# Kernel tuning notes

Measured on AMD Instinct MI355X. Metric: run time of the kernel, lower is better.

## Reference

```python
import math
import jax
import jax.numpy as jnp
from jax import lax

D_MODEL = 2048
BATCH = 4
SEQ = 2048
DEPTH = 1
DEC_BATCH = 128
DEC_SEQ = 4
PAST_LEN = 16384

MIX_A = D_MODEL // 2
MIX_B = D_MODEL - MIX_A
GDN_HEADS = 8
GDN_DK = MIX_A // GDN_HEADS
GDN_DV = MIX_A // GDN_HEADS
QK_W = GDN_HEADS * GDN_DK
QKV_W = 2 * QK_W + GDN_HEADS * GDN_DV
CONV_W = 4
CHUNK = 64
POOL_WINDOWS = (2, 4, 8, 16)
POOL_GROUPS = len(POOL_WINDOWS)
POOL_CH = MIX_B // POOL_GROUPS
POOL_BUF = max(POOL_WINDOWS) - 1
N_MEM = 256
X_HEADS = 4
X_HEAD_DIM = D_MODEL // X_HEADS
EPS = 1e-6
COL_ZA = QKV_W
COL_A = COL_ZA + GDN_HEADS * GDN_DV
COL_B = COL_A + GDN_HEADS
COL_U = COL_B + GDN_HEADS
COL_ZB = COL_U + MIX_B
IN_COLS = COL_ZB + MIX_B


def rmsnorm(x, g):
    xf = x.astype(jnp.float32)
    y = xf * lax.rsqrt(jnp.mean(xf * xf, axis=-1, keepdims=True) + EPS) * g.astype(jnp.float32)
    return y.astype(x.dtype)


def l2norm(x):
    xf = x.astype(jnp.float32)
    return xf * lax.rsqrt(jnp.sum(xf * xf, axis=-1, keepdims=True) + EPS)


def short_conv(x, buf, w):
    t_len = x.shape[1]
    ext = jnp.concatenate([buf.astype(x.dtype), x], axis=1)
    y = sum(ext[:, j:j + t_len] * w[j] for j in range(CONV_W))
    return jax.nn.silu(y), ext[:, ext.shape[1] - (CONV_W - 1):]


def gated_delta_rule(q, k, v, g, beta, s0, chunk):
    bsz, t_len, n_h, _ = q.shape
    dv = v.shape[-1]
    n_c = t_len // chunk

    def blocks(a):
        a = a.astype(jnp.float32).reshape((bsz, n_c, chunk, n_h) + a.shape[3:])
        return jnp.moveaxis(a, (1, 3), (0, 2))

    qc, kc, vc, bc = blocks(q), blocks(k), blocks(v), blocks(beta)
    gc = jnp.cumsum(blocks(g), axis=-1)
    kb = kc * bc[..., None]
    vb = vc * bc[..., None]
    idx = jnp.arange(chunk)
    incl = idx[:, None] >= idx[None, :]
    strict = idx[:, None] > idx[None, :]
    diff = gc[..., :, None] - gc[..., None, :]
    decay_incl = jnp.exp(jnp.where(incl, diff, -jnp.inf))
    decay_strict = jnp.where(strict, decay_incl, 0.0)
    low = jnp.einsum('nbhik,nbhjk->nbhij', kb, kc) * decay_strict
    eye = jnp.eye(chunk, dtype=jnp.float32)
    t_inv = lax.linalg.triangular_solve(low + eye, jnp.broadcast_to(eye, low.shape),
                                        left_side=True, lower=True, unit_diagonal=True)
    u = jnp.einsum('nbhij,nbhjv->nbhiv', t_inv, vb)
    w = jnp.einsum('nbhij,nbhjk->nbhik', t_inv, kb * jnp.exp(gc)[..., None])
    a_intra = jnp.einsum('nbhik,nbhjk->nbhij', qc, kc) * decay_incl

    def step(s, xs):
        q_, k_, u_, w_, g_, a_ = xs
        v_new = u_ - jnp.einsum('bhck,bhkv->bhcv', w_, s)
        o = (jnp.einsum('bhck,bhkv->bhcv', q_ * jnp.exp(g_)[..., None], s)
             + jnp.einsum('bhij,bhjv->bhiv', a_, v_new))
        g_last = g_[..., -1]
        k_dec = k_ * jnp.exp(g_last[..., None] - g_)[..., None]
        s = s * jnp.exp(g_last)[..., None, None] + jnp.einsum('bhck,bhcv->bhkv', k_dec, v_new)
        return s, o

    s_fin, o = lax.scan(step, s0.astype(jnp.float32), (qc, kc, u, w, gc, a_intra))
    o = jnp.moveaxis(o, (0, 2), (1, 3)).reshape(bsz, t_len, n_h, dv)
    return o, s_fin


def multiscale_pool(u, buf, pos0, pool_w, pool_scale):
    bsz, t_len, c = u.shape
    ext = jnp.concatenate([buf.astype(u.dtype), u], axis=1)
    cs = jnp.cumsum(ext.astype(jnp.float32), axis=1)
    cs = jnp.concatenate([jnp.zeros((bsz, 1, c), jnp.float32), cs], axis=1)
    pos = pos0 + jnp.arange(t_len)
    outs = []
    for gi, win in enumerate(POOL_WINDOWS):
        sl = slice(gi * POOL_CH, (gi + 1) * POOL_CH)
        hi = cs[:, POOL_BUF + 1:POOL_BUF + 1 + t_len, sl]
        lo = cs[:, POOL_BUF + 1 - win:POOL_BUF + 1 - win + t_len, sl]
        cnt = jnp.minimum(win, pos + 1).astype(jnp.float32)[None, :, None]
        d = (hi - lo) / cnt - u[:, :, sl].astype(jnp.float32)
        outs.append(jnp.einsum('btc,cd->btd', d.astype(u.dtype), pool_w[gi]))
    y = jnp.concatenate(outs, axis=-1) * pool_scale
    return y, ext[:, ext.shape[1] - POOL_BUF:]


def memory_kv(mem, norm_mem, w_ck, w_cv):
    bsz, n_mem, _ = mem.shape
    hm = rmsnorm(mem, norm_mem)
    mk = (hm @ w_ck).reshape(bsz, n_mem, X_HEADS, X_HEAD_DIM)
    mv = (hm @ w_cv).reshape(bsz, n_mem, X_HEADS, X_HEAD_DIM)
    return mk, mv


def hybrid_layer(x, mem_k, mem_v, s0, conv_buf, pool_buf, pos0, chunk,
                 norm_mix, w_in, conv_w, a_log, dt_bias, gdn_norm, pool_w, pool_scale, w_out,
                 norm_cross, w_cq, w_co):
    bsz, t_len, _ = x.shape
    h = rmsnorm(x, norm_mix)
    proj = h @ w_in
    qkv, conv_new = short_conv(proj[..., :QKV_W], conv_buf, conv_w)
    q = l2norm(qkv[..., :QK_W].reshape(bsz, t_len, GDN_HEADS, GDN_DK)) * (GDN_DK ** -0.5)
    k = l2norm(qkv[..., QK_W:2 * QK_W].reshape(bsz, t_len, GDN_HEADS, GDN_DK))
    v = qkv[..., 2 * QK_W:].reshape(bsz, t_len, GDN_HEADS, GDN_DV)
    z_a = proj[..., COL_ZA:COL_A].reshape(bsz, t_len, GDN_HEADS, GDN_DV)
    beta = jax.nn.sigmoid(proj[..., COL_B:COL_U].astype(jnp.float32))
    g = -jnp.exp(a_log.astype(jnp.float32)) * jax.nn.softplus(
        proj[..., COL_A:COL_B].astype(jnp.float32) + dt_bias.astype(jnp.float32))
    o, s_new = gated_delta_rule(q, k, v, g, beta, s0, chunk)
    o_a = (rmsnorm(o.astype(x.dtype), gdn_norm) * jax.nn.silu(z_a)).reshape(bsz, t_len, MIX_A)
    pooled, pool_new = multiscale_pool(proj[..., COL_U:COL_ZB], pool_buf, pos0, pool_w, pool_scale)
    o_b = pooled * jax.nn.silu(proj[..., COL_ZB:])
    x = x + jnp.concatenate([o_a, o_b], axis=-1) @ w_out
    h2 = rmsnorm(x, norm_cross)
    qx = (h2 @ w_cq).reshape(bsz, t_len, X_HEADS, X_HEAD_DIM)
    scores = jnp.einsum('bthd,bmhd->bhtm', qx, mem_k).astype(jnp.float32) * (X_HEAD_DIM ** -0.5)
    probs = jax.nn.softmax(scores, axis=-1).astype(x.dtype)
    ctx = jnp.einsum('bhtm,bmhd->bthd', probs, mem_v).reshape(bsz, t_len, D_MODEL)
    x = x + ctx @ w_co
    return x, s_new, conv_new, pool_new


def setup_inputs(seed: int = 0) -> dict:
    key = jax.random.key(seed)
    ks = jax.random.split(key, 26)
    f32 = jnp.float32
    n_l = DEPTH

    def nrm(k, shape, scale):
        return jax.random.normal(k, shape, f32) * scale

    def gain(k, shape):
        return 1.0 + 0.02 * jax.random.normal(k, shape, f32)

    dt = jnp.exp(jax.random.uniform(ks[11], (n_l, GDN_HEADS), f32, math.log(1e-3), math.log(1e-1)))
    dt_bias = dt + jnp.log(-jnp.expm1(-dt))
    a_log = jnp.log(jax.random.uniform(ks[12], (n_l, GDN_HEADS), f32, 1.0, 16.0))
    return {
        "x_prompt": nrm(ks[0], (BATCH, SEQ, D_MODEL), 1.0),
        "x_sample": nrm(ks[1], (DEC_BATCH, DEC_SEQ, D_MODEL), 1.0),
        "mem_prompt": nrm(ks[2], (BATCH, N_MEM, D_MODEL), 1.0),
        "cache_mem_k": nrm(ks[3], (n_l, DEC_BATCH, N_MEM, X_HEADS, X_HEAD_DIM), 1.0),
        "cache_mem_v": nrm(ks[4], (n_l, DEC_BATCH, N_MEM, X_HEADS, X_HEAD_DIM), 1.0),
        "state_delta": nrm(ks[5], (n_l, DEC_BATCH, GDN_HEADS, GDN_DK, GDN_DV), 0.1),
        "state_conv": nrm(ks[6], (n_l, DEC_BATCH, CONV_W - 1, QKV_W), 1.0),
        "state_pool": nrm(ks[7], (n_l, DEC_BATCH, POOL_BUF, MIX_B), 1.0),
        "norm_mix": gain(ks[8], (n_l, D_MODEL)),
        "w_in": nrm(ks[9], (n_l, D_MODEL, IN_COLS), D_MODEL ** -0.5),
        "conv_w": nrm(ks[10], (n_l, CONV_W, QKV_W), CONV_W ** -0.5),
        "a_log": a_log,
        "dt_bias": dt_bias,
        "gdn_norm": gain(ks[13], (n_l, GDN_DV)),
        "pool_w": nrm(ks[14], (n_l, POOL_GROUPS, POOL_CH, POOL_CH), POOL_CH ** -0.5),
        "pool_scale": gain(ks[15], (n_l, MIX_B)),
        "w_out": nrm(ks[16], (n_l, D_MODEL, D_MODEL), D_MODEL ** -0.5),
        "norm_mem": gain(ks[17], (n_l, D_MODEL)),
        "norm_cross": gain(ks[18], (n_l, D_MODEL)),
        "w_cq": nrm(ks[19], (n_l, D_MODEL, D_MODEL), D_MODEL ** -0.5),
        "w_ck": nrm(ks[20], (n_l, D_MODEL, D_MODEL), D_MODEL ** -0.5),
        "w_cv": nrm(ks[21], (n_l, D_MODEL, D_MODEL), D_MODEL ** -0.5),
        "w_co": nrm(ks[22], (n_l, D_MODEL, D_MODEL), D_MODEL ** -0.5),
        "norm_final": gain(ks[23], (D_MODEL,)),
    }


def reference(x_prompt, x_sample, mem_prompt, cache_mem_k, cache_mem_v, state_delta, state_conv,
              state_pool, norm_mix, w_in, conv_w, a_log, dt_bias, gdn_norm, pool_w, pool_scale,
              w_out, norm_mem, norm_cross, w_cq, w_ck, w_cv, w_co, norm_final):
    xp, xs = x_prompt, x_sample
    bp, tp, _ = xp.shape
    ts = xs.shape[1]
    chunk_p = min(CHUNK, tp)
    mk_l, mv_l, dp_l, cp_l, pp_l, ds_l, cs_l, ps_l = [], [], [], [], [], [], [], []
    for l in range(DEPTH):
        lw = dict(norm_mix=norm_mix[l], w_in=w_in[l], conv_w=conv_w[l], a_log=a_log[l],
                  dt_bias=dt_bias[l], gdn_norm=gdn_norm[l], pool_w=pool_w[l],
                  pool_scale=pool_scale[l], w_out=w_out[l], norm_cross=norm_cross[l],
                  w_cq=w_cq[l], w_co=w_co[l])
        mk_p, mv_p = memory_kv(mem_prompt, norm_mem[l], w_ck[l], w_cv[l])
        xp, d_p, c_p, p_p = hybrid_layer(
            xp, mk_p, mv_p,
            jnp.zeros((bp, GDN_HEADS, GDN_DK, GDN_DV), jnp.float32),
            jnp.zeros((bp, CONV_W - 1, QKV_W), xp.dtype),
            jnp.zeros((bp, POOL_BUF, MIX_B), xp.dtype),
            0, chunk_p, **lw)
        xs, d_s, c_s, p_s = hybrid_layer(
            xs, cache_mem_k[l], cache_mem_v[l], state_delta[l], state_conv[l], state_pool[l],
            PAST_LEN, ts, **lw)
        mk_l.append(mk_p); mv_l.append(mv_p); dp_l.append(d_p); cp_l.append(c_p); pp_l.append(p_p)
        ds_l.append(d_s); cs_l.append(c_s); ps_l.append(p_s)
    y_prompt = rmsnorm(xp, norm_final)
    y_sample = rmsnorm(xs, norm_final)
    return (y_prompt, y_sample, jnp.stack(mk_l), jnp.stack(mv_l), jnp.stack(dp_l), jnp.stack(cp_l),
            jnp.stack(pp_l), jnp.stack(ds_l), jnp.stack(cs_l), jnp.stack(ps_l))
```

## Files before the change

### kernel.hip

```cpp
#include <hip/hip_runtime.h>
#include <hip/hip_cooperative_groups.h>
#include <cstdio>
#include <cstdint>

typedef unsigned short bf16_t;
typedef short bf16x8 __attribute__((ext_vector_type(8)));
typedef float f32x4 __attribute__((ext_vector_type(4)));
#define DEV __device__ __forceinline__
#define LAS __attribute__((address_space(3)))

constexpr int D = 2048, TP = 8192, TS = 512, TT = 8704, SEQ = 2048, NB = 4, SB = 128;
constexpr int NPJ = 6144;
constexpr int C_ZA = 3072, C_U = 4096, C_ZB = 5120;
constexpr int NWIN = 6272;
constexpr float EPS = 1e-6f;
constexpr int LDB = 2112, LDP = 1088, LDM = 288;

constexpr size_t O_YP = 0, O_YS = 16777216, O_MK = 17825792, O_MV = 19922944, O_DP = 22020096, O_CP = 22544384,
                 O_PP = 22581248, O_DS = 22642688, O_CS = 39419904, O_PS = 40599552;

constexpr size_t al256(size_t x) { return (x + 255) & ~(size_t)255; }
constexpr size_t WS_BAR = 0;
constexpr size_t WS_WIN = 16384;
constexpr size_t WS_WOUT = WS_WIN + (size_t)NWIN * LDB * 2;
// ... 414 lines not shown
#pragma unroll
            for (int e = 0; e < 8; ++e) {
                float a = 0.f;
#pragma unroll
                for (int j = 0; j < 4; ++j) {
                    const uint4 u = raw[r + j];
                    const unsigned wd = (e < 2 ? u.x : (e < 4 ? u.y : (e < 6 ? u.z : u.w)));
                    const float xv = (e & 1) ? bfhi(wd) : bflo(wd);
                    a += w[j][e] * xv;
                }
                y[e] = silu_f(a); ss += y[e] * y[e];
            }
            if (mat < 2) {
                ss += __shfl_xor(ss, 1); ss += __shfl_xor(ss, 2); ss += __shfl_xor(ss, 4); ss += __shfl_xor(ss, 8);
                float inv = rsqrtf(ss + EPS); if (mat == 0) inv *= 0.08838834764831845f;
#pragma unroll
                for (int e = 0; e < 8; ++e) y[e] *= inv;
            }
            uint4 o; o.x = cvt_pk_bf16(y[0], y[1]); o.y = cvt_pk_bf16(y[2], y[3]); o.z = cvt_pk_bf16(y[4], y[5]); o.w = cvt_pk_bf16(y[6], y[7]);
            *(uint4*)(dst + (tl0 + r) * QS + cv * 8) = o;
        }
    }
    __syncthreads();
    {
        const float glast = gcs[63];
        if (tid == 0) *gE = __expf(glast);
#pragma unroll
        for (int i = 0; i < 4; ++i) {
            const int ci = tid + 256 * i, t = ci >> 4, cc = (ci & 15) * 8;
            const uint4 u = *(const uint4*)(qs + t * QS + cc);
            const float e = __expf(gcs[t]);
            uint4 o; o.x = cvt_pk_bf16(bflo(u.x) * e, bfhi(u.x) * e); o.y = cvt_pk_bf16(bflo(u.y) * e, bfhi(u.y) * e);
            o.z = cvt_pk_bf16(bflo(u.z) * e, bfhi(u.z) * e); o.w = cvt_pk_bf16(bflo(u.w) * e, bfhi(u.w) * e);
            *(uint4*)(gQ + t * 128 + cc) = o;
        }
        const float dk = __expf(glast - gcs[lane]);
#pragma unroll 8
        for (int i = 0; i < 32; ++i) { const int d = wid * 32 + i; gKT[d * 64 + lane] = f2bf(bf2f(ks[lane * QS + d]) * dk); }
    }
    f32x4 kk[4], qk[4];
    {
        const int fr = lane & 15, fq = lane >> 4, it = wid;
        bf16x8 kfi[4], qfi[4];
#pragma unroll
        for (int s = 0; s < 4; ++s) { kfi[s] = *(const bf16x8*)(ks + (it * 16 + fr) * QS + s * 32 + fq * 8); qfi[s] = *(const bf16x8*)(qs + (it * 16 + fr) * QS + s * 32 + fq * 8); }
#pragma unroll
        for (int jt = 0; jt < 4; ++jt) {
            kk[jt] = (f32x4){0.f, 0.f, 0.f, 0.f}; qk[jt] = (f32x4){0.f, 0.f, 0.f, 0.f};
#pragma unroll
            for (int s = 0; s < 4; ++s) {
                const bf16x8 kfj = *(const bf16x8*)(ks + (jt * 16 + fr) * QS + s * 32 + fq * 8);
                kk[jt] = __builtin_amdgcn_mfma_f32_16x16x32_bf16(kfi[s], kfj, kk[jt], 0, 0, 0);
                qk[jt] = __builtin_amdgcn_mfma_f32_16x16x32_bf16(kfj, qfi[s], qk[jt], 0, 0, 0);
            }
        }
    }
    __syncthreads();
    {
        const int fr = lane & 15, fq = lane >> 4, it = wid;
#pragma unroll
        for (int jt = 0; jt < 4; ++jt) {
            const int j = jt * 16 + fr; const float gj = gcs[j];
            f32x4 lv;
#pragma unroll
            for (int e = 0; e < 4; ++e) { const int i = it * 16 + fq * 4 + e; lv[e] = (i > j) ? bts[i] * kk[jt][e] * __expf(gcs[i] - gj) : 0.f; }
            *(f32x4*)(lowT + j * 68 + it * 16 + fq * 4) = lv;
            const int i2 = it * 16 + fr; const float gi = gcs[i2];
            f32x4 av;
#pragma unroll
            for (int e = 0; e < 4; ++e) { const int j2 = jt * 16 + fq * 4 + e; av[e] = (i2 >= j2) ? qk[jt][e] * __expf(gi - gcs[j2]) : 0.f; }
            store_bf4(gA + i2 * 64 + jt * 16 + fq * 4, av);
        }
    }
    __syncthreads();
    {
        const int cc = tid & 127; const bool isw = tid >= 128;
        bf16_t* src = isw ? ks : vs;
#pragma unroll 1
        for (int ib = 0; ib < 4; ++ib) {
            f32x2_t acc[8];
#pragma unroll
            for (int r = 0; r < 16; ++r) { const int j = ib * 16 + r; float f = bts[j]; if (isw) f *= __expf(gcs[j]); acc[r >> 1][r & 1] = f * bf2f(src[j * QS + cc]); }
            const float* lrow = lowT + ib * 16;
#pragma unroll 4
            for (int j = 0; j < ib * 16; ++j) {
                const float xj = -bf2f(src[j * QS + cc]); const f32x2_t nx = {xj, xj};
                const f32x4 l0 = *(const f32x4*)(lrow + j * 68), l1 = *(const f32x4*)(lrow + j * 68 + 4), l2 = *(const f32x4*)(lrow + j * 68 + 8), l3 = *(const f32x4*)(lrow + j * 68 + 12);
                acc[0] += (f32x2_t){l0[0], l0[1]} * nx; acc[1] += (f32x2_t){l0[2], l0[3]} * nx; acc[2] += (f32x2_t){l1[0], l1[1]} * nx; acc[3] += (f32x2_t){l1[2], l1[3]} * nx;
                acc[4] += (f32x2_t){l2[0], l2[1]} * nx; acc[5] += (f32x2_t){l2[2], l2[3]} * nx; acc[6] += (f32x2_t){l3[0], l3[1]} * nx; acc[7] += (f32x2_t){l3[2], l3[3]} * nx;
            }
#pragma unroll
            for (int r2 = 0; r2 < 15; ++r2) {
                asm volatile("" ::: "memory");
                const float xj = -acc[r2 >> 1][r2 & 1]; const f32x2_t nx = {xj, xj};
                const float* lp = lrow + (ib * 16 + r2) * 68;
#pragma unroll
                for (int q = (r2 + 1) >> 2; q < 4; ++q) {
                    const f32x4 l = *(const f32x4*)(lp + q * 4);
                    acc[2 * q] += (f32x2_t){l[0], l[1]} * nx; acc[2 * q + 1] += (f32x2_t){l[2], l[3]} * nx;
                }
            }
#pragma unroll
            for (int r = 0; r < 16; ++r) {
                const int j = ib * 16 + r; const float xv = acc[r >> 1][r & 1]; const bf16_t xb = f2bf(xv);
                src[j * QS + cc] = xb;
                if (isw) gW[j * 128 + cc] = xb; else gU[j * 128 + cc] = xv;
            }
        }
    }
    __syncthreads();
}

#define LDS_BARRIER() do { asm volatile("s_waitcnt lgkmcnt(0)" ::: "memory"); __builtin_amdgcn_s_barrier(); asm volatile("" ::: "memory"); } while (0)
DEV void gdn_scan_item(const Params& p, int item, unsigned char* lds) {
    int tid = threadIdx.x & 255; asm volatile("" : "+v"(tid)); const int lane = tid & 63, w = tid >> 6, fr = lane & 15, fq = lane >> 4;
    const int s = item & 7, bh = item >> 3;
    const int b = bh >> 3, h = bh & 7;
    bf16_t* ST = (bf16_t*)lds;
    bf16_t* VT = ST + 16 * QS;
    const bf16_t* gW = (const bf16_t*)(p.ws + WS_GW) + (size_t)bh * 32 * 8192;
    const bf16_t* gQ = (const bf16_t*)(p.ws + WS_GQ) + (size_t)bh * 32 * 8192;
    const bf16_t* gKT = (const bf16_t*)(p.ws + WS_GKT) + (size_t)bh * 32 * 8192;
    const bf16_t* gA = (const bf16_t*)(p.ws + WS_GA) + (size_t)bh * 32 * 4096;
    const float* gU = (const float*)(p.ws + WS_GU) + (size_t)bh * 32 * 8192;
    const float* gE = (const float*)(p.ws + WS_GE) + bh * 32;
    float* obuf = (float*)(p.ws + WS_O);
    f32x4 S0 = {0.f, 0.f, 0.f, 0.f}, S1 = {0.f, 0.f, 0.f, 0.f};
    for (int i = tid; i < 16 * QS / 2; i += 256) ((unsigned*)ST)[i] = 0u;
    bf16x8 fw[4], fqg[4], fa[2], fk0[2], fk1[2]; f32x4 uu; float eg;
#define SCAN_LOAD(ch) do { \
        const bf16_t* W_ = gW + (size_t)(ch) * 8192 + (w * 16 + fr) * 128 + fq * 8; const bf16_t* Q_ = gQ + (size_t)(ch) * 8192 + (w * 16 + fr) * 128 + fq * 8; \
        _Pragma("unroll") for (int k_ = 0; k_ < 4; ++k_) { fw[k_] = *(const bf16x8*)(W_ + k_ * 32); fqg[k_] = *(const bf16x8*)(Q_ + k_ * 32); } \
        const bf16_t* A_ = gA + (size_t)(ch) * 4096 + (w * 16 + fr) * 64 + fq * 8; fa[0] = *(const bf16x8*)(A_); fa[1] = *(const bf16x8*)(A_ + 32); \
        const bf16_t* K_ = gKT + (size_t)(ch) * 8192 + (w * 32 + fr) * 64 + fq * 8; fk0[0] = *(const bf16x8*)(K_); fk0[1] = *(const bf16x8*)(K_ + 32); \
        fk1[0] = *(const bf16x8*)(K_ + 16 * 64); fk1[1] = *(const bf16x8*)(K_ + 16 * 64 + 32); \
        const float* U_ = gU + (size_t)(ch) * 8192 + (w * 16 + fq * 4) * 128 + s * 16 + fr; uu[0] = U_[0]; uu[1] = U_[128]; uu[2] = U_[256]; uu[3] = U_[384]; \
        eg = gE[ch]; } while (0)
    SCAN_LOAD(0);
    __syncthreads();
    for (int ch = 0; ch < 32; ++ch) {
        bf16x8 cw[4], cq[4], ca[2], ck0[2], ck1[2]; f32x4 cu = uu; const float ceg = eg;
#pragma unroll
        for (int k = 0; k < 4; ++k) { cw[k] = fw[k]; cq[k] = fqg[k]; }
        ca[0] = fa[0]; ca[1] = fa[1]; ck0[0] = fk0[0]; ck0[1] = fk0[1]; ck1[0] = fk1[0]; ck1[1] = fk1[1];
        if (ch + 1 < 32) SCAN_LOAD(ch + 1);
        f32x4 ws_ = {0.f, 0.f, 0.f, 0.f}, oo = {0.f, 0.f, 0.f, 0.f};
#pragma unroll
        for (int k = 0; k < 4; ++k) {
            const bf16x8 sf = *(const bf16x8*)(ST + fr * QS + k * 32 + fq * 8);
            ws_ = __builtin_amdgcn_mfma_f32_16x16x32_bf16(cw[k], sf, ws_, 0, 0, 0);
            oo = __builtin_amdgcn_mfma_f32_16x16x32_bf16(cq[k], sf, oo, 0, 0, 0);
        }
        const f32x4 vn = cu - ws_;
        store_bf4(VT + fr * 72 + w * 16 + fq * 4, vn);
        LDS_BARRIER();
        const bf16x8 v0 = *(const bf16x8*)(VT + fr * 72 + fq * 8), v1 = *(const bf16x8*)(VT + fr * 72 + 32 + fq * 8);
        oo = __builtin_amdgcn_mfma_f32_16x16x32_bf16(ca[0], v0, oo, 0, 0, 0);
        oo = __builtin_amdgcn_mfma_f32_16x16x32_bf16(ca[1], v1, oo, 0, 0, 0);
        S0 = S0 * ceg; S1 = S1 * ceg;
        S0 = __builtin_amdgcn_mfma_f32_16x16x32_bf16(ck0[0], v0, S0, 0, 0, 0);
        S0 = __builtin_amdgcn_mfma_f32_16x16x32_bf16(ck0[1], v1, S0, 0, 0, 0);
        S1 = __builtin_amdgcn_mfma_f32_16x16x32_bf16(ck1[0], v0, S1, 0, 0, 0);
        S1 = __builtin_amdgcn_mfma_f32_16x16x32_bf16(ck1[1], v1, S1, 0, 0, 0);
        store_bf4(ST + fr * QS + w * 32 + fq * 4, S0);
        store_bf4(ST + fr * QS + w * 32 + 16 + fq * 4, S1);
        {
            float* op = obuf + (size_t)(b * SEQ + ch * 64 + w * 16 + fq * 4) * 1024 + h * 128 + s * 16 + fr;
            op[0] = oo[0]; op[1024] = oo[1]; op[2048] = oo[2]; op[3072] = oo[3];
        }
        LDS_BARRIER();
    }
#undef SCAN_LOAD
    {
        float* dp = p.out + O_DP + ((size_t)bh * 128 + w * 32 + fq * 4) * 128 + s * 16 + fr;
#pragma unroll
        for (int e = 0; e < 4; ++e) { dp[e * 128] = S0[e]; dp[(16 + e) * 128] = S1[e]; }
    }
    __syncthreads();
}

DEV void gdn_sample_item(const Params& p, int item, unsigned char* lds) {
    int tid = threadIdx.x & 255; asm volatile("" : "+v"(tid)); const int lane = tid & 63, wid = tid >> 6;
    const int sb = item >> 3, h = item & 7, half = tid >> 7, c = tid & 127;
    const int r0 = TP + sb * 4;
    const bf16_t* proj = (const bf16_t*)(p.ws + WS_PROJ);
    const float* ab = (const float*)(p.ws + WS_AB);
    float* ksh = (float*)lds;
    float* qsh = ksh + 512;
    float* red = qsh + 512;
    float* red2 = red + 32;
    float* part = red2 + 32;
    float* opart = part + 1024;
    float qv[4], kv[4], vv[4];
#pragma unroll
    for (int m = 0; m < 3; ++m) {
        const int col = m * 1024 + h * 128 + c;
        float x[7], wj[4];
#pragma unroll
        for (int j = 0; j < 3; ++j) x[j] = p.in[6][((size_t)sb * 3 + j) * 3072 + col];
#pragma unroll
        for (int t = 0; t < 4; ++t) x[3 + t] = bf2f(proj[(size_t)(r0 + t) * NPJ + col]);
#pragma unroll
        for (int j = 0; j < 4; ++j) wj[j] = p.in[10][j * 3072 + col];
#pragma unroll
        for (int t = 0; t < 4; ++t) {
// ... 200 lines not shown
#endif
#ifndef REP5
#define REP5 1
#endif
#ifndef REP6
#define REP6 1
#endif
#ifndef REP7
#define REP7 1
#endif
#ifndef REP8
#define REP8 1
#endif
#ifndef REP9
#define REP9 1
#endif
#ifndef REP10
#define REP10 1
#endif
#ifndef REP11
#define REP11 1
#endif
#ifndef REP12
#define REP12 1
#endif
#ifndef NLAUNCH
#define NLAUNCH 1
#endif
#define GRID_BAR() do { if (NLAUNCH == 1) xcd_barrier(bar); } while (0)
#define IN_PH(k) (p.ph_lo <= (k) && (k) < p.ph_hi)
__global__ void __launch_bounds__(512) hymba_fwd(Params p) {
    __shared__ __attribute__((aligned(16))) unsigned char lds[131072];
    __shared__ uint4 xb_words;
    int tid = threadIdx.x; asm volatile("" : "+v"(tid)); const int lane = tid & 63, wid = tid >> 6;
    const int vb = __builtin_amdgcn_readfirstlane(tid >> 8);
    unsigned char* vlds = lds + vb * 65536;
    const int G = gridDim.x, bid = blockIdx.x, VG = 2 * G, vbid = 2 * bid + vb;
    if (tid == 0) xb_words = make_uint4(0u, 0u, 0u, 0u);
    __syncthreads();
    XcdBarrier bar; bar.bar = (unsigned*)(p.ws + WS_BAR); bar.x = 0; bar.st = (volatile LAS unsigned*)&xb_words;
    if (NLAUNCH == 1) bar = xcd_barrier_post((unsigned*)(p.ws + WS_BAR), (volatile LAS unsigned*)&xb_words);
    unsigned char* ws = p.ws;
    bf16_t* Wt_in = (bf16_t*)(ws + WS_WIN); bf16_t* Wt_out = (bf16_t*)(ws + WS_WOUT); bf16_t* Wt_cq = (bf16_t*)(ws + WS_WCQ); bf16_t* Wt_co = (bf16_t*)(ws + WS_WCO);
    bf16_t* Wt_ckv = (bf16_t*)(ws + WS_WCKV); bf16_t* Wt_pool = (bf16_t*)(ws + WS_WPOOL);
    bf16_t* hbuf = (bf16_t*)(ws + WS_H); bf16_t* hm = (bf16_t*)(ws + WS_HM); bf16_t* proj = (bf16_t*)(ws + WS_PROJ); float* ab = (float*)(ws + WS_AB);
    bf16_t* mkb = (bf16_t*)(ws + WS_MKB); bf16_t* mvt = (bf16_t*)(ws + WS_MVT); bf16_t* dpl = (bf16_t*)(ws + WS_DPL); bf16_t* mix = (bf16_t*)(ws + WS_MIX);
    bf16_t* x1 = (bf16_t*)(ws + WS_X1); bf16_t* qx = (bf16_t*)(ws + WS_QX); float* sc = (float*)(ws + WS_SC); bf16_t* pb = (bf16_t*)(ws + WS_PB);
    bf16_t* ctx = (bf16_t*)(ws + WS_CTX); bf16_t* x2 = (bf16_t*)(ws + WS_X2); float* obuf = (float*)(ws + WS_O);
#define VLOOP(t, N) for (int t##0_ = 2 * bid, t = min(t##0_ + vb, (N) - 1); t##0_ < (N); t##0_ += VG, t = min(t##0_ + vb, (N) - 1))

    if (IN_PH(0)) {
        const int NT_IN = 98 * 16, NT_SQ = 32 * 16;
        const int total = NT_IN + 5 * NT_SQ + 32;
        VLOOP(t, total) {
            if (t < NT_IN) { const int nt = t >> 4, kt = t & 15; transpose_tile(p.in[9], 6160, nt * 64, true, kt * 128, Wt_in + (size_t)nt * 64 * LDB, LDB, (float*)vlds); }
            else if (t < NT_IN + 5 * NT_SQ) {
                const int u = t - NT_IN, j = u >> 9, v = u & 511, nt = v >> 4, kt = v & 15;
                const float* src = p.in[j == 0 ? 16 : (j == 1 ? 19 : (j == 2 ? 22 : (j == 3 ? 20 : 21)))];
                bf16_t* dst = j == 0 ? Wt_out : (j == 1 ? Wt_cq : (j == 2 ? Wt_co : (j == 3 ? Wt_ckv : Wt_ckv + (size_t)D * LDB)));
                transpose_tile(src, D, nt * 64, false, kt * 128, dst + (size_t)nt * 64 * LDB, LDB, (float*)vlds);
            } else {
                const int u = t - NT_IN - 5 * NT_SQ, g = u >> 3, v = u & 7, nt = v >> 1, kt = v & 1;
                transpose_tile(p.in[14] + (size_t)g * 65536, 256, nt * 64, false, kt * 128, Wt_pool + ((size_t)g * 256 + nt * 64) * LDM, LDM, (float*)vlds);
            }
        }
        for (int r = bid * 8 + wid; r < TT + 1024; r += G * 8) {
            if (r < TP) rmsnorm_row_bf16(p.in[0] + (size_t)r * D, p.in[8], hbuf + (size_t)r * LDB, lane);
            else if (r < TT) rmsnorm_row_bf16(p.in[1] + (size_t)(r - TP) * D, p.in[8], hbuf + (size_t)r * LDB, lane);
            else rmsnorm_row_bf16(p.in[2] + (size_t)(r - TT) * D, p.in[17], hm + (size_t)(r - TT) * LDB, lane);
        }
    }
    GRID_BAR();
    if (IN_PH(1)) {
        for (int t = bid; t < 32 * 24; t += G) { int nt, mt; tile_map(t, 32, 24, mt, nt);
            EpiProj e{mt * 256, nt * 256, proj, ab, p.out};
            gemm256_tile(hbuf + (size_t)mt * 256 * LDB, LDB, Wt_in + (size_t)nt * 256 * LDB, LDB, D, lds, e);
        }
        VLOOP(t, 4 * 48 + 256) {
            if (t < 192) { const int mt = t & 3, nt = t >> 2;
                EpiProj e{TP + mt * 128, nt * 128, proj, ab, p.out};
                gemm_tile<64>(hbuf + (size_t)(TP + mt * 128) * LDB, LDB, Wt_in + (size_t)nt * 128 * LDB, LDB, D, vlds, e);
            } else { const int u = t - 192, mt = u & 7, nt = u >> 3;
                EpiMKV e{mt * 128, nt * 128, mkb, mvt, p.out};
                gemm_tile<64>(hm + (size_t)mt * 128 * LDB, LDB, Wt_ckv + (size_t)nt * 128 * LDB, LDB, D, vlds, e);
            }
        }
        for (int rt = bid * 8 + wid; rt < TT / 16; rt += G * 8) ab_rows16(hbuf, Wt_in + (size_t)NPJ * LDB, ab, rt, lane);
    }
    GRID_BAR();
    if (IN_PH(2)) {
        VLOOP(t, 1024) gdn_prep_chunk(p, t, vlds);
        for (int i = bid * 512 + tid; i < TP * 128; i += G * 512) {
            const int row = i >> 7, c8 = (i & 127) * 8, g = c8 >> 8;
            if (g == 0) pool_d_prompt<2>(proj, dpl, row, c8); else if (g == 1) pool_d_prompt<4>(proj, dpl, row, c8);
            else if (g == 2) pool_d_prompt<8>(proj, dpl, row, c8); else pool_d_prompt<16>(proj, dpl, row, c8);
        }
        for (int i = TP * 128 + bid * 512 + tid; i < TT * 128; i += G * 512) {
            const int row = i >> 7, c8 = (i & 127) * 8, g = c8 >> 8, win = 2 << g;
            float acc[8] = {0.f, 0.f, 0.f, 0.f, 0.f, 0.f, 0.f, 0.f}, self[8];
            const int tloc = (row - TP) & 3;
            for (int k = 0; k < win; ++k) {
                const int tt = tloc - k;
                if (tt >= 0) {
                    const uint4 u = *(const uint4*)(proj + (size_t)(row - k) * NPJ + C_U + c8);
                    const float f[8] = {bflo(u.x), bfhi(u.x), bflo(u.y), bfhi(u.y), bflo(u.z), bfhi(u.z), bflo(u.w), bfhi(u.w)};
#pragma unroll
                    for (int e = 0; e < 8; ++e) { acc[e] += f[e]; if (k == 0) self[e] = f[e]; }
                } else {
                    const float* sp = p.in[7] + ((size_t)((row - TP) >> 2) * 15 + (15 + tt)) * 1024 + c8;
                    const f32x4 s0 = *(const f32x4*)sp, s1 = *(const f32x4*)(sp + 4);
                    acc[0] += s0[0]; acc[1] += s0[1]; acc[2] += s0[2]; acc[3] += s0[3]; acc[4] += s1[0]; acc[5] += s1[1]; acc[6] += s1[2]; acc[7] += s1[3];
                }
            }
            const float ic = 1.f / (float)win;
            uint4 o; o.x = cvt_pk_bf16(acc[0] * ic - self[0], acc[1] * ic - self[1]); o.y = cvt_pk_bf16(acc[2] * ic - self[2], acc[3] * ic - self[3]);
            o.z = cvt_pk_bf16(acc[4] * ic - self[4], acc[5] * ic - self[5]); o.w = cvt_pk_bf16(acc[6] * ic - self[6], acc[7] * ic - self[7]);
            *(uint4*)(dpl + (size_t)row * LDP + c8) = o;
        }
        for (int i = bid * 512 + tid; i < SB * 11 * 256; i += G * 512) {
            const int c4 = (i & 255) * 4, rr = (i >> 8) % 11, sb = (i >> 8) / 11;
            *(f32x4*)(p.out + O_PS + ((size_t)sb * 15 + rr) * 1024 + c4) = *(const f32x4*)(p.in[7] + ((size_t)sb * 15 + rr + 4) * 1024 + c4);
        }
    }
    GRID_BAR();
    if (IN_PH(3)) {
        const int NSC = 256, NSM = 1024, NPL = 68 * 8;
        const int nsb = G >> 1;
        if (bid < nsb) {
            if (G == 256) {
                const int x = bid & 7, j = bid >> 3;
                gdn_scan_item(p, ((x * 4 + (j >> 2)) << 3) | ((j & 3) << 1) | vb, vlds);
            } else
            for (int t0 = 2 * bid; t0 < NSC; t0 += 2 * nsb) gdn_scan_item(p, min(t0 + vb, NSC - 1), vlds);
        } else {
            const int ob = bid - nsb, no = G - nsb;
            for (int t0 = 2 * ob; t0 < NSM; t0 += 2 * no) gdn_sample_item(p, min(t0 + vb, NSM - 1), vlds);
            for (int t0 = 2 * ob; t0 < NPL; t0 += 2 * no) { const int t = min(t0 + vb, NPL - 1); int nt, mt; tile_map(t, 68, 8, mt, nt); const int g = nt >> 1;
                EpiPool e{mt * 128, nt * 128, proj, p.in[15], mix};
                gemm_tile<64>(dpl + (size_t)mt * 128 * LDP + g * 256, LDP, Wt_pool + (size_t)nt * 128 * LDM, LDM, 256, vlds, e);
            }
        }
    }
    GRID_BAR();
    if (IN_PH(4)) {
        for (int i = bid * 512 + tid; i < TP * 8 * 16; i += G * 512) {
            const int l16 = i & 15, rh = i >> 4, h = rh & 7, row = rh >> 3;
            const float* op = obuf + (size_t)row * 1024 + h * 128 + l16 * 8;
            const f32x4 a = *(const f32x4*)op, b4 = *(const f32x4*)(op + 4);
            float ss = a[0] * a[0] + a[1] * a[1] + a[2] * a[2] + a[3] * a[3] + b4[0] * b4[0] + b4[1] * b4[1] + b4[2] * b4[2] + b4[3] * b4[3];
            ss += __shfl_xor(ss, 1); ss += __shfl_xor(ss, 2); ss += __shfl_xor(ss, 4); ss += __shfl_xor(ss, 8);
            const float rs = rsqrtf(ss * (1.f / 128.f) + EPS);
            const f32x4 g0 = *(const f32x4*)(p.in[13] + l16 * 8), g1 = *(const f32x4*)(p.in[13] + l16 * 8 + 4);
            const uint4 z = *(const uint4*)(proj + (size_t)row * NPJ + C_ZA + h * 128 + l16 * 8);
            uint4 o;
            o.x = cvt_pk_bf16(a[0] * rs * g0[0] * silu_f(bflo(z.x)), a[1] * rs * g0[1] * silu_f(bfhi(z.x)));
            o.y = cvt_pk_bf16(a[2] * rs * g0[2] * silu_f(bflo(z.y)), a[3] * rs * g0[3] * silu_f(bfhi(z.y)));
            o.z = cvt_pk_bf16(b4[0] * rs * g1[0] * silu_f(bflo(z.z)), b4[1] * rs * g1[1] * silu_f(bfhi(z.z)));
            o.w = cvt_pk_bf16(b4[2] * rs * g1[2] * silu_f(bflo(z.w)), b4[3] * rs * g1[3] * silu_f(bfhi(z.w)));
            *(uint4*)(mix + (size_t)row * LDB + h * 128 + l16 * 8) = o;
        }
    }
    GRID_BAR();
    if (IN_PH(5)) {
        for (int t = bid; t < 32 * 8; t += G) { int nt, mt; tile_map(t, 32, 8, mt, nt);
            EpiResid e{p.in[0] + (size_t)mt * 256 * D + nt * 256, x1 + (size_t)mt * 256 * LDB + nt * 256};
            gemm256_tile(mix + (size_t)mt * 256 * LDB, LDB, Wt_out + (size_t)nt * 256 * LDB, LDB, D, lds, e);
        }
        VLOOP(t, 8 * 32) { const int mt = t & 7, nt = t >> 3;
            EpiResid e{p.in[1] + (size_t)mt * 64 * D + nt * 64, x1 + (size_t)(TP + mt * 64) * LDB + nt * 64};
            gemm_tile<32>(mix + (size_t)(TP + mt * 64) * LDB, LDB, Wt_out + (size_t)nt * 64 * LDB, LDB, D, vlds, e);
        }
    }
    GRID_BAR();
    if (IN_PH(6))
    for (int r = bid * 8 + wid; r < TT; r += G * 8) rmsnorm_row_from_bf16<false>(x1 + (size_t)r * LDB, p.in[18], hbuf + (size_t)r * LDB, lane);
    GRID_BAR();
    if (IN_PH(7)) {
        VLOOP(t, 8 * 32) { const int mt = t & 7, nt = t >> 3;
            EpiBf e{qx + (size_t)(TP + mt * 64) * LDB + nt * 64, LDB};
            gemm_tile<32>(hbuf + (size_t)(TP + mt * 64) * LDB, LDB, Wt_cq + (size_t)nt * 64 * LDB, LDB, D, vlds, e);
        }
    }
    GRID_BAR();
    if (IN_PH(7)) {
        const int ng = G >> 1;
        if (bid < ng) {
            for (int t = bid; t < 32 * 8; t += ng) { int nt, mt; tile_map(t, 32, 8, mt, nt);
                EpiBf e{qx + (size_t)mt * 256 * LDB + nt * 256, LDB};
                gemm256_tile(hbuf + (size_t)mt * 256 * LDB, LDB, Wt_cq + (size_t)nt * 256 * LDB, LDB, D, lds, e);
            }
        } else {
            const int ob = bid - ng, no = G - ng;
            for (int t0 = 2 * ob; t0 < 512; t0 += 2 * no) attn_sample_item(p, min(t0 + vb, 511), vlds);
        }
    }
    GRID_BAR();
    if (IN_PH(8)) {
        const int NS1 = 16 * 16 * 2;
        VLOOP(t, NS1) { const int bhd = t >> 5, v = t & 31, mt = v >> 1, nt = v & 1, b = bhd >> 2, hd = bhd & 3;
            EpiF32s e{sc + (size_t)(b * SEQ + mt * 128) * 1024 + hd * 256 + nt * 128, 1024, 0.04419417382415922f};
            gemm_tile<64>(qx + (size_t)(b * SEQ + mt * 128) * LDB + hd * 512, LDB, mkb + (size_t)(b * 256 + nt * 128) * LDB + hd * 512, LDB, 512, vlds, e);
        }
    }
    GRID_BAR();
    if (IN_PH(9))
    for (int r = bid * 8 + wid; r < TP * 4; r += G * 8) {
        const f32x4 v = *(const f32x4*)(sc + (size_t)r * 256 + lane * 4);
        const float mx = wave_max(fmaxf(fmaxf(v[0], v[1]), fmaxf(v[2], v[3])));
        f32x4 e; e[0] = __expf(v[0] - mx); e[1] = __expf(v[1] - mx); e[2] = __expf(v[2] - mx); e[3] = __expf(v[3] - mx);
        const float inv = 1.f / wave_sum(e[0] + e[1] + e[2] + e[3]);
        store_bf4(pb + (size_t)(r >> 2) * LDP + (r & 3) * 256 + lane * 4, e * inv);
    }
    GRID_BAR();
    if (IN_PH(10)) {
        VLOOP(t, 16 * 16 * 4) { const int bhd = t >> 6, v = t & 63, mt = v >> 2, nt = v & 3, b = bhd >> 2, hd = bhd & 3;
            EpiBf e{ctx + (size_t)(b * SEQ + mt * 128) * LDB + hd * 512 + nt * 128, LDB};
            gemm_tile<64>(pb + (size_t)(b * SEQ + mt * 128) * LDP + hd * 256, LDP, mvt + ((size_t)b * D + hd * 512 + nt * 128) * LDM, LDM, 256, vlds, e);
        }
    }
    GRID_BAR();
    if (IN_PH(11)) {
        for (int t = bid; t < 32 * 8; t += G) { int nt, mt; tile_map(t, 32, 8, mt, nt);
            EpiResidB e{x1 + (size_t)mt * 256 * LDB + nt * 256, x2 + (size_t)mt * 256 * LDB + nt * 256};
            gemm256_tile(ctx + (size_t)mt * 256 * LDB, LDB, Wt_co + (size_t)nt * 256 * LDB, LDB, D, lds, e);
        }
        VLOOP(t, 8 * 32) { const int mt = t & 7, nt = t >> 3;
            EpiResidB e{x1 + (size_t)(TP + mt * 64) * LDB + nt * 64, x2 + (size_t)(TP + mt * 64) * LDB + nt * 64};
            gemm_tile<32>(ctx + (size_t)(TP + mt * 64) * LDB, LDB, Wt_co + (size_t)nt * 64 * LDB, LDB, D, vlds, e);
        }
    }
    GRID_BAR();
    if (IN_PH(12))
    for (int r = bid * 8 + wid; r < TT; r += G * 8) rmsnorm_row_from_bf16<true>(x2 + (size_t)r * LDB, p.in[23], p.out + (r < TP ? O_YP + (size_t)r * D : O_YS + (size_t)(r - TP) * D), lane);
}

extern "C" void kernel_launch(void* const* d_in, const int* in_sizes, int n_in, void* d_out, int out_size, void* d_ws, size_t ws_size, hipStream_t stream) {
    static int grid = 0;
    if (grid == 0) {
        if (n_in != 24 || ws_size < WS_END) { fprintf(stderr, "kernel_launch: need 24 inputs and %zu bytes of workspace (got %d, %zu)\n", (size_t)WS_END, n_in, ws_size); grid = -1; return; }
        int dev = 0, cus = 0, per_cu = 0;
        hipGetDevice(&dev);
        hipDeviceGetAttribute(&cus, hipDeviceAttributeMultiprocessorCount, dev);
        if (hipOccupancyMaxActiveBlocksPerMultiprocessor(&per_cu, (const void*)hymba_fwd, 512, 0) != hipSuccess || per_cu < 1) { fprintf(stderr, "kernel_launch: occupancy query failed\n"); grid = -1; return; }
        if (per_cu > 1) per_cu = 1;
        grid = cus * per_cu;
        fprintf(stderr, "kernel_launch: grid %d (%d per CU)\n", grid, per_cu);
    }
    if (grid < 0) return;
    hipMemsetAsync((char*)d_ws + WS_BAR, 0, 16384, stream);
    Params p{};
    for (int i = 0; i < 24; ++i) p.in[i] = (const float*)d_in[i];
    p.out = (float*)d_out; p.ws = (unsigned char*)d_ws;
    if (NLAUNCH == 1) {
        p.ph_lo = 0; p.ph_hi = 13;
        void* args[] = {&p};
        hipError_t e = hipLaunchCooperativeKernel((const void*)hymba_fwd, dim3(grid), dim3(512), args, 0, stream);
        if (e != hipSuccess) fprintf(stderr, "kernel_launch: cooperative launch failed: %s (grid %d)\n", hipGetErrorString(e), grid);
    } else {
        for (int k = 0; k < 13; ++k) { p.ph_lo = k; p.ph_hi = k + 1; hipLaunchKernelGGL(hymba_fwd, dim3(grid), dim3(512), 0, stream, p); }
    }
}
```

Before: 1.082 ms.

## Retile GDN scan workspace layouts and deepen scan prefetch pipeline

The chunk-prep stage now writes gQ, gKT, gA, gW and gU in 32-column blocked layouts, so the scan's per-lane loads become contiguous with constant byte offsets. The scan loop is unrolled six ways with rotating register buffers: the W/Q/U fragments are prefetched two chunks ahead and the A/K fragments one chunk ahead. The per-chunk decay is read with readlane from one preloaded register instead of a load per chunk. Per-phase thread locals are moved inside each phase, apparently to shorten live ranges. The deeper prefetch raises register pressure and could cause spills.

Result: no change. 1.078 ms (-0.4%).

```diff
diff --git a/kernel.hip b/kernel.hip
--- a/kernel.hip
+++ b/kernel.hip
@@ -470,11 +470,11 @@
             const float e = __expf(gcs[t]);
             uint4 o; o.x = cvt_pk_bf16(bflo(u.x) * e, bfhi(u.x) * e); o.y = cvt_pk_bf16(bflo(u.y) * e, bfhi(u.y) * e);
             o.z = cvt_pk_bf16(bflo(u.z) * e, bfhi(u.z) * e); o.w = cvt_pk_bf16(bflo(u.w) * e, bfhi(u.w) * e);
-            *(uint4*)(gQ + t * 128 + cc) = o;
+            *(uint4*)(gQ + (cc >> 5) * 2048 + t * 32 + (cc & 31)) = o;
         }
         const float dk = __expf(glast - gcs[lane]);
 #pragma unroll 8
-        for (int i = 0; i < 32; ++i) { const int d = wid * 32 + i; gKT[d * 64 + lane] = f2bf(bf2f(ks[lane * QS + d]) * dk); }
+        for (int i = 0; i < 32; ++i) { const int d = wid * 32 + i; gKT[(lane >> 5) * 4096 + d * 32 + (lane & 31)] = f2bf(bf2f(ks[lane * QS + d]) * dk);     }
     }
     f32x4 kk[4], qk[4];
     {
@@ -507,7 +507,7 @@
             f32x4 av;
 #pragma unroll
             for (int e = 0; e < 4; ++e) { const int j2 = jt * 16 + fq * 4 + e; av[e] = (i2 >= j2) ? qk[jt][e] * __expf(gi - gcs[j2]) : 0.f; }
-            store_bf4(gA + i2 * 64 + jt * 16 + fq * 4, av);
+            store_bf4(gA + (jt >> 1) * 2048 + i2 * 32 + (jt & 1) * 16 + fq * 4, av);
         }
     }
     __syncthreads();
@@ -542,7 +542,8 @@
             for (int r = 0; r < 16; ++r) {
                 const int j = ib * 16 + r; const float xv = acc[r >> 1][r & 1]; const bf16_t xb = f2bf(xv);
                 src[j * QS + cc] = xb;
-                if (isw) gW[j * 128 + cc] = xb; else gU[j * 128 + cc] = xv;
+                if (isw) gW[(cc >> 5) * 2048 + j * 32 + (cc & 31)] = xb;
+                else gU[(((((cc >> 4) * 4 + (j >> 4)) * 4 + (j & 3)) * 4 + ((j >> 2) & 3)) << 4) + (cc & 15)] = xv;
             }
         }
     }
@@ -550,65 +551,71 @@
 }
 
 #define LDS_BARRIER() do { asm volatile("s_waitcnt lgkmcnt(0)" ::: "memory"); __builtin_amdgcn_s_barrier(); asm volatile("" ::: "memory"); } while (0)
+struct ScanEarly { bf16x8 w[4], q[4]; f32x4 u; };
+struct ScanLate { bf16x8 a[2], k0[2], k1[2]; };
 DEV void gdn_scan_item(const Params& p, int item, unsigned char* lds) {
     int tid = threadIdx.x & 255; asm volatile("" : "+v"(tid)); const int lane = tid & 63, w = tid >> 6, fr = lane & 15, fq = lane >> 4;
     const int s = item & 7, bh = item >> 3;
     const int b = bh >> 3, h = bh & 7;
     bf16_t* ST = (bf16_t*)lds;
     bf16_t* VT = ST + 16 * QS;
-    const bf16_t* gW = (const bf16_t*)(p.ws + WS_GW) + (size_t)bh * 32 * 8192;
-    const bf16_t* gQ = (const bf16_t*)(p.ws + WS_GQ) + (size_t)bh * 32 * 8192;
-    const bf16_t* gKT = (const bf16_t*)(p.ws + WS_GKT) + (size_t)bh * 32 * 8192;
-    const bf16_t* gA = (const bf16_t*)(p.ws + WS_GA) + (size_t)bh * 32 * 4096;
-    const float* gU = (const float*)(p.ws + WS_GU) + (size_t)bh * 32 * 8192;
+    const char* bW = (const char*)((const bf16_t*)(p.ws + WS_GW) + (size_t)bh * 32 * 8192);
+    const char* bQ = (const char*)((const bf16_t*)(p.ws + WS_GQ) + (size_t)bh * 32 * 8192);
+    const char* bK = (const char*)((const bf16_t*)(p.ws + WS_GKT) + (size_t)bh * 32 * 8192);
+    const char* bA = (const char*)((const bf16_t*)(p.ws + WS_GA) + (size_t)bh * 32 * 4096);
+    const char* bU = (const char*)((const float*)(p.ws + WS_GU) + (size_t)bh * 32 * 8192);
     const float* gE = (const float*)(p.ws + WS_GE) + bh * 32;
     float* obuf = (float*)(p.ws + WS_O);
     f32x4 S0 = {0.f, 0.f, 0.f, 0.f}, S1 = {0.f, 0.f, 0.f, 0.f};
     for (int i = tid; i < 16 * QS / 2; i += 256) ((unsigned*)ST)[i] = 0u;
-    bf16x8 fw[4], fqg[4], fa[2], fk0[2], fk1[2]; f32x4 uu; float eg;
-#define SCAN_LOAD(ch) do { \
-        const bf16_t* W_ = gW + (size_t)(ch) * 8192 + (w * 16 + fr) * 128 + fq * 8; const bf16_t* Q_ = gQ + (size_t)(ch) * 8192 + (w * 16 + fr) * 128 + fq * 8; \
-        _Pragma("unroll") for (int k_ = 0; k_ < 4; ++k_) { fw[k_] = *(const bf16x8*)(W_ + k_ * 32); fqg[k_] = *(const bf16x8*)(Q_ + k_ * 32); } \
-        const bf16_t* A_ = gA + (size_t)(ch) * 4096 + (w * 16 + fr) * 64 + fq * 8; fa[0] = *(const bf16x8*)(A_); fa[1] = *(const bf16x8*)(A_ + 32); \
-        const bf16_t* K_ = gKT + (size_t)(ch) * 8192 + (w * 32 + fr) * 64 + fq * 8; fk0[0] = *(const bf16x8*)(K_); fk0[1] = *(const bf16x8*)(K_ + 32); \
-        fk1[0] = *(const bf16x8*)(K_ + 16 * 64); fk1[1] = *(const bf16x8*)(K_ + 16 * 64 + 32); \
-        const float* U_ = gU + (size_t)(ch) * 8192 + (w * 16 + fq * 4) * 128 + s * 16 + fr; uu[0] = U_[0]; uu[1] = U_[128]; uu[2] = U_[256]; uu[3] = U_[384]; \
-        eg = gE[ch]; } while (0)
-    SCAN_LOAD(0);
-    __syncthreads();
-    for (int ch = 0; ch < 32; ++ch) {
-        bf16x8 cw[4], cq[4], ca[2], ck0[2], ck1[2]; f32x4 cu = uu; const float ceg = eg;
-#pragma unroll
-        for (int k = 0; k < 4; ++k) { cw[k] = fw[k]; cq[k] = fqg[k]; }
-        ca[0] = fa[0]; ca[1] = fa[1]; ck0[0] = fk0[0]; ck0[1] = fk0[1]; ck1[0] = fk1[0]; ck1[1] = fk1[1];
-        if (ch + 1 < 32) SCAN_LOAD(ch + 1);
-        f32x4 ws_ = {0.f, 0.f, 0.f, 0.f}, oo = {0.f, 0.f, 0.f, 0.f};
-#pragma unroll
-        for (int k = 0; k < 4; ++k) {
-            const bf16x8 sf = *(const bf16x8*)(ST + fr * QS + k * 32 + fq * 8);
-            ws_ = __builtin_amdgcn_mfma_f32_16x16x32_bf16(cw[k], sf, ws_, 0, 0, 0);
-            oo = __builtin_amdgcn_mfma_f32_16x16x32_bf16(cq[k], sf, oo, 0, 0, 0);
-        }
-        const f32x4 vn = cu - ws_;
-        store_bf4(VT + fr * 72 + w * 16 + fq * 4, vn);
-        LDS_BARRIER();
-        const bf16x8 v0 = *(const bf16x8*)(VT + fr * 72 + fq * 8), v1 = *(const bf16x8*)(VT + fr * 72 + 32 + fq * 8);
-        oo = __builtin_amdgcn_mfma_f32_16x16x32_bf16(ca[0], v0, oo, 0, 0, 0);
-        oo = __builtin_amdgcn_mfma_f32_16x16x32_bf16(ca[1], v1, oo, 0, 0, 0);
-        S0 = S0 * ceg; S1 = S1 * ceg;
-        S0 = __builtin_amdgcn_mfma_f32_16x16x32_bf16(ck0[0], v0, S0, 0, 0, 0);
-        S0 = __builtin_amdgcn_mfma_f32_16x16x32_bf16(ck0[1], v1, S0, 0, 0, 0);
-        S1 = __builtin_amdgcn_mfma_f32_16x16x32_bf16(ck1[0], v0, S1, 0, 0, 0);
-        S1 = __builtin_amdgcn_mfma_f32_16x16x32_bf16(ck1[1], v1, S1, 0, 0, 0);
-        store_bf4(ST + fr * QS + w * 32 + fq * 4, S0);
-        store_bf4(ST + fr * QS + w * 32 + 16 + fq * 4, S1);
-        {
-            float* op = obuf + (size_t)(b * SEQ + ch * 64 + w * 16 + fq * 4) * 1024 + h * 128 + s * 16 + fr;
-            op[0] = oo[0]; op[1024] = oo[1]; op[2048] = oo[2]; op[3072] = oo[3];
-        }
-        LDS_BARRIER();
-    }
-#undef SCAN_LOAD
+    const float egv = gE[lane & 31];
+    const unsigned offWQ = (unsigned)(((w * 16 + fr) * 32 + fq * 8) * 2), offA = offWQ;
+    const unsigned offK = (unsigned)(((w * 32 + fr) * 32 + fq * 8) * 2), offU = (unsigned)((((s * 4 + w) * 16 + fq) * 16 + fr) * 4);
+    ScanEarly E0, E1, E2; ScanLate L0, L1;
+#define LOAD_E(F, ch) do { \
+        const char* W_ = bW + (size_t)(ch) * 16384; const char* Q_ = bQ + (size_t)(ch) * 16384; \
+        _Pragma("unroll") for (int k_ = 0; k_ < 4; ++k_) { F.w[k_] = *(const bf16x8*)(W_ + (offWQ + k_ * 4096)); F.q[k_] = *(const bf16x8*)(Q_ + (offWQ + k_ * 4096)); } \
+        const char* U_ = bU + (size_t)(ch) * 32768; F.u[0] = *(const float*)(U_ + offU); F.u[1] = *(const float*)(U_ + (offU + 256)); F.u[2] = *(const float*)(U_ + (offU + 512)); F.u[3] = *(const float*)(U_ + (offU + 768)); \
+        } while (0)
+#define LOAD_L(F, ch) do { \
+        const char* A_ = bA + (size_t)(ch) * 8192; F.a[0] = *(const bf16x8*)(A_ + offA); F.a[1] = *(const bf16x8*)(A_ + (offA + 4096)); \
+        const char* K_ = bK + (size_t)(ch) * 16384; F.k0[0] = *(const bf16x8*)(K_ + offK); F.k0[1] = *(const bf16x8*)(K_ + (offK + 8192)); \
+        F.k1[0] = *(const bf16x8*)(K_ + (offK + 1024)); F.k1[1] = *(const bf16x8*)(K_ + (offK + 1024 + 8192)); \
+        } while (0)
+#define SCAN_STEP(X, XL, Y, YL, ch) do { \
+        if ((ch) + 2 < 32) LOAD_E(XL, (ch) + 2); \
+        if ((ch) + 1 < 32) LOAD_L(YL, (ch) + 1); \
+        const float ceg = __builtin_bit_cast(float, __builtin_amdgcn_readlane(__builtin_bit_cast(int, egv), (ch))); \
+        f32x4 ws_ = {0.f, 0.f, 0.f, 0.f}, oo = {0.f, 0.f, 0.f, 0.f}; \
+        _Pragma("unroll") for (int k = 0; k < 4; ++k) { \
+            const bf16x8 sf = *(const bf16x8*)(ST + fr * QS + k * 32 + fq * 8); \
+            ws_ = __builtin_amdgcn_mfma_f32_16x16x32_bf16(X.w[k], sf, ws_, 0, 0, 0); \
+            oo = __builtin_amdgcn_mfma_f32_16x16x32_bf16(X.q[k], sf, oo, 0, 0, 0); } \
+        store_bf4(VT + fr * 72 + w * 16 + fq * 4, X.u - ws_); \
+        LDS_BARRIER(); \
+        const bf16x8 v0 = *(const bf16x8*)(VT + fr * 72 + fq * 8), v1 = *(const bf16x8*)(VT + fr * 72 + 32 + fq * 8); \
+        oo = __builtin_amdgcn_mfma_f32_16x16x32_bf16(Y.a[0], v0, oo, 0, 0, 0); \
+        oo = __builtin_amdgcn_mfma_f32_16x16x32_bf16(Y.a[1], v1, oo, 0, 0, 0); \
+        S0 = S0 * ceg; S1 = S1 * ceg; \
+        S0 = __builtin_amdgcn_mfma_f32_16x16x32_bf16(Y.k0[0], v0, S0, 0, 0, 0); \
+        S0 = __builtin_amdgcn_mfma_f32_16x16x32_bf16(Y.k0[1], v1, S0, 0, 0, 0); \
+        S1 = __builtin_amdgcn_mfma_f32_16x16x32_bf16(Y.k1[0], v0, S1, 0, 0, 0); \
+        S1 = __builtin_amdgcn_mfma_f32_16x16x32_bf16(Y.k1[1], v1, S1, 0, 0, 0); \
+        store_bf4(ST + fr * QS + w * 32 + fq * 4, S0); \
+        store_bf4(ST + fr * QS + w * 32 + 16 + fq * 4, S1); \
+        { float* op = obuf + (size_t)(b * SEQ + (ch) * 64 + w * 16 + fq * 4) * 1024 + h * 128 + s * 16 + fr; \
+          op[0] = oo[0]; op[1024] = oo[1]; op[2048] = oo[2]; op[3072] = oo[3]; } \
+        LDS_BARRIER(); } while (0)
+    LOAD_E(E0, 0); LOAD_L(L0, 0); LOAD_E(E1, 1);
+    __syncthreads();
+    for (int ch = 0; ch < 30; ch += 6) {
+        SCAN_STEP(E0, E2, L0, L1, ch);     SCAN_STEP(E1, E0, L1, L0, ch + 1); SCAN_STEP(E2, E1, L0, L1, ch + 2);
+        SCAN_STEP(E0, E2, L1, L0, ch + 3); SCAN_STEP(E1, E0, L0, L1, ch + 4); SCAN_STEP(E2, E1, L1, L0, ch + 5);
+    }
+    SCAN_STEP(E0, E2, L0, L1, 30); SCAN_STEP(E1, E0, L1, L0, 31);
+#undef SCAN_STEP
+#undef LOAD_E
+#undef LOAD_L
     {
         float* dp = p.out + O_DP + ((size_t)bh * 128 + w * 32 + fq * 4) * 128 + s * 16 + fr;
 #pragma unroll
@@ -875,11 +882,10 @@
 __global__ void __launch_bounds__(512) hymba_fwd(Params p) {
     __shared__ __attribute__((aligned(16))) unsigned char lds[131072];
     __shared__ uint4 xb_words;
-    int tid = threadIdx.x; asm volatile("" : "+v"(tid)); const int lane = tid & 63, wid = tid >> 6;
-    const int vb = __builtin_amdgcn_readfirstlane(tid >> 8);
-    unsigned char* vlds = lds + vb * 65536;
-    const int G = gridDim.x, bid = blockIdx.x, VG = 2 * G, vbid = 2 * bid + vb;
-    if (tid == 0) xb_words = make_uint4(0u, 0u, 0u, 0u);
+    const int G = gridDim.x, bid = blockIdx.x, VG = 2 * G;
+    if (threadIdx.x == 0) xb_words = make_uint4(0u, 0u, 0u, 0u);
+#define PH_LOCALS int tid = threadIdx.x; asm volatile("" : "+v"(tid)); const int lane = tid & 63, wid = tid >> 6; const int vb = __builtin_amdgcn_readfirstlane(tid >> 8); \
+    unsigned char* vlds = lds + vb * 65536; (void)lane; (void)wid; (void)vlds;
     __syncthreads();
     XcdBarrier bar; bar.bar = (unsigned*)(p.ws + WS_BAR); bar.x = 0; bar.st = (volatile LAS unsigned*)&xb_words;
     if (NLAUNCH == 1) bar = xcd_barrier_post((unsigned*)(p.ws + WS_BAR), (volatile LAS unsigned*)&xb_words);
@@ -892,7 +898,7 @@
     bf16_t* ctx = (bf16_t*)(ws + WS_CTX); bf16_t* x2 = (bf16_t*)(ws + WS_X2); float* obuf = (float*)(ws + WS_O);
 #define VLOOP(t, N) for (int t##0_ = 2 * bid, t = min(t##0_ + vb, (N) - 1); t##0_ < (N); t##0_ += VG, t = min(t##0_ + vb, (N) - 1))
 
-    if (IN_PH(0)) {
+    if (IN_PH(0)) { PH_LOCALS
         const int NT_IN = 98 * 16, NT_SQ = 32 * 16;
         const int total = NT_IN + 5 * NT_SQ + 32;
         VLOOP(t, total) {
@@ -914,7 +920,7 @@
         }
     }
     GRID_BAR();
-    if (IN_PH(1)) {
+    if (IN_PH(1)) { PH_LOCALS
         for (int t = bid; t < 32 * 24; t += G) { int nt, mt; tile_map(t, 32, 24, mt, nt);
             EpiProj e{mt * 256, nt * 256, proj, ab, p.out};
             gemm256_tile(hbuf + (size_t)mt * 256 * LDB, LDB, Wt_in + (size_t)nt * 256 * LDB, LDB, D, lds, e);
@@ -931,7 +937,7 @@
         for (int rt = bid * 8 + wid; rt < TT / 16; rt += G * 8) ab_rows16(hbuf, Wt_in + (size_t)NPJ * LDB, ab, rt, lane);
     }
     GRID_BAR();
-    if (IN_PH(2)) {
+    if (IN_PH(2)) { PH_LOCALS
         VLOOP(t, 1024) gdn_prep_chunk(p, t, vlds);
         for (int i = bid * 512 + tid; i < TP * 128; i += G * 512) {
             const int row = i >> 7, c8 = (i & 127) * 8, g = c8 >> 8;
@@ -966,7 +972,7 @@
         }
     }
     GRID_BAR();
-    if (IN_PH(3)) {
+    if (IN_PH(3)) { PH_LOCALS
         const int NSC = 256, NSM = 1024, NPL = 68 * 8;
         const int nsb = G >> 1;
         if (bid < nsb) {
@@ -985,7 +991,7 @@
         }
     }
     GRID_BAR();
-    if (IN_PH(4)) {
+    if (IN_PH(4)) { PH_LOCALS
         for (int i = bid * 512 + tid; i < TP * 8 * 16; i += G * 512) {
             const int l16 = i & 15, rh = i >> 4, h = rh & 7, row = rh >> 3;
             const float* op = obuf + (size_t)row * 1024 + h * 128 + l16 * 8;
@@ -1004,7 +1010,7 @@
         }
     }
     GRID_BAR();
-    if (IN_PH(5)) {
+    if (IN_PH(5)) { PH_LOCALS
         for (int t = bid; t < 32 * 8; t += G) { int nt, mt; tile_map(t, 32, 8, mt, nt);
             EpiResid e{p.in[0] + (size_t)mt * 256 * D + nt * 256, x1 + (size_t)mt * 256 * LDB + nt * 256};
             gemm256_tile(mix + (size_t)mt * 256 * LDB, LDB, Wt_out + (size_t)nt * 256 * LDB, LDB, D, lds, e);
@@ -1015,17 +1021,18 @@
         }
     }
     GRID_BAR();
-    if (IN_PH(6))
+    if (IN_PH(6)) { PH_LOCALS
     for (int r = bid * 8 + wid; r < TT; r += G * 8) rmsnorm_row_from_bf16<false>(x1 + (size_t)r * LDB, p.in[18], hbuf + (size_t)r * LDB, lane);
-    GRID_BAR();
-    if (IN_PH(7)) {
+    }
+    GRID_BAR();
+    if (IN_PH(7)) { PH_LOCALS
         VLOOP(t, 8 * 32) { const int mt = t & 7, nt = t >> 3;
             EpiBf e{qx + (size_t)(TP + mt * 64) * LDB + nt * 64, LDB};
             gemm_tile<32>(hbuf + (size_t)(TP + mt * 64) * LDB, LDB, Wt_cq + (size_t)nt * 64 * LDB, LDB, D, vlds, e);
         }
     }
     GRID_BAR();
-    if (IN_PH(7)) {
+    if (IN_PH(7)) { PH_LOCALS
         const int ng = G >> 1;
         if (bid < ng) {
             for (int t = bid; t < 32 * 8; t += ng) { int nt, mt; tile_map(t, 32, 8, mt, nt);
@@ -1038,7 +1045,7 @@
         }
     }
     GRID_BAR();
-    if (IN_PH(8)) {
+    if (IN_PH(8)) { PH_LOCALS
         const int NS1 = 16 * 16 * 2;
         VLOOP(t, NS1) { const int bhd = t >> 5, v = t & 31, mt = v >> 1, nt = v & 1, b = bhd >> 2, hd = bhd & 3;
             EpiF32s e{sc + (size_t)(b * SEQ + mt * 128) * 1024 + hd * 256 + nt * 128, 1024, 0.04419417382415922f};
@@ -1046,7 +1053,7 @@
         }
     }
     GRID_BAR();
-    if (IN_PH(9))
+    if (IN_PH(9)) { PH_LOCALS
     for (int r = bid * 8 + wid; r < TP * 4; r += G * 8) {
         const f32x4 v = *(const f32x4*)(sc + (size_t)r * 256 + lane * 4);
         const float mx = wave_max(fmaxf(fmaxf(v[0], v[1]), fmaxf(v[2], v[3])));
@@ -1054,15 +1061,16 @@
         const float inv = 1.f / wave_sum(e[0] + e[1] + e[2] + e[3]);
         store_bf4(pb + (size_t)(r >> 2) * LDP + (r & 3) * 256 + lane * 4, e * inv);
     }
-    GRID_BAR();
-    if (IN_PH(10)) {
+    }
+    GRID_BAR();
+    if (IN_PH(10)) { PH_LOCALS
         VLOOP(t, 16 * 16 * 4) { const int bhd = t >> 6, v = t & 63, mt = v >> 2, nt = v & 3, b = bhd >> 2, hd = bhd & 3;
             EpiBf e{ctx + (size_t)(b * SEQ + mt * 128) * LDB + hd * 512 + nt * 128, LDB};
             gemm_tile<64>(pb + (size_t)(b * SEQ + mt * 128) * LDP + hd * 256, LDP, mvt + ((size_t)b * D + hd * 512 + nt * 128) * LDM, LDM, 256, vlds, e);
         }
     }
     GRID_BAR();
-    if (IN_PH(11)) {
+    if (IN_PH(11)) { PH_LOCALS
         for (int t = bid; t < 32 * 8; t += G) { int nt, mt; tile_map(t, 32, 8, mt, nt);
             EpiResidB e{x1 + (size_t)mt * 256 * LDB + nt * 256, x2 + (size_t)mt * 256 * LDB + nt * 256};
             gemm256_tile(ctx + (size_t)mt * 256 * LDB, LDB, Wt_co + (size_t)nt * 256 * LDB, LDB, D, lds, e);
@@ -1073,8 +1081,9 @@
         }
     }
     GRID_BAR();
-    if (IN_PH(12))
+    if (IN_PH(12)) { PH_LOCALS
     for (int r = bid * 8 + wid; r < TT; r += G * 8) rmsnorm_row_from_bf16<true>(x2 + (size_t)r * LDB, p.in[23], p.out + (r < TP ? O_YP + (size_t)r * D : O_YS + (size_t)(r - TP) * D), lane);
+    }
 }
 
 extern "C" void kernel_launch(void* const* d_in, const int* in_sizes, int n_in, void* d_out, int out_size, void* d_ws, size_t ws_size, hipStream_t stream) {
```
